# Performance work log

Measured on AMD Instinct MI355X. Metric: run time of the kernel, lower is better.

The kernel has to match this reference:

```python
"""Hybrid diffusion / flow-matching backbone layer over latent tokens with a context prefix.

Inputs:
  x      (BATCH, SEQ, D_MODEL)      noisy latent tokens (flattened GRID_W-wide latent grid)
  c      (BATCH, D_MODEL)           per-sample conditioning vector (timestep + pooled condition)
  ctx    (BATCH, CTX_LEN, D_MODEL)  context tokens (un-noised prefix, no grid, no position)
  c_ctx  (D_MODEL,)                 learned constant modulation vector for context tokens
  per-layer weights stacked on a leading DEPTH axis.
Output:
  latent stream (BATCH, SEQ, D_MODEL).

Per layer (pre-RMSNorm + adaLN shift/scale/gate on every sub-layer):
  1. macaron half-step SwiGLU FFN (residual weight 1/2)
  2. gated parallel token mixer on one normalised input: one combined input projection split into
     branch A (grouped-query attention, per-head RMS QK-norm, 2-D axial rotary on latent tokens;
     latent queries read latent + context keys in one softmax, context queries read context only)
     and branch B (real part of the 2-D DFT over (positions, group channels) for 4 channel groups,
     latent and context as separate sequences); each branch mapped to D_MODEL, merged with per-channel
     sigmoid gates from the input, then one output projection
  3. macaron half-step SwiGLU FFN (residual weight 1/2)
"""
import jax, jax.numpy as jnp
from jax import lax

D_MODEL = 1024
BATCH = 8
SEQ = 2048
DEPTH = 1

GRID_W = 64
CTX_LEN = 256
HEAD_DIM = 128
N_Q_HEADS = D_MODEL // HEAD_DIM
N_KV_HEADS = N_Q_HEADS // 4
GQA_GROUP = N_Q_HEADS // N_KV_HEADS
Q_WIDTH = N_Q_HEADS * HEAD_DIM
KV_WIDTH = N_KV_HEADS * HEAD_DIM
FOURIER_GROUP = 128
N_FOURIER_GROUPS = 4
FOURIER_WIDTH = N_FOURIER_GROUPS * FOURIER_GROUP
N_BRANCHES = 2
IN_WIDTH = Q_WIDTH + 2 * KV_WIDTH + FOURIER_WIDTH + N_BRANCHES * D_MODEL
D_FF = 2816
Q_BLOCK = 128
AXIS_ROPE_DIM = HEAD_DIM // 2
ROPE_THETA = 10000.0
EPS = 1e-6
N_MOD = 9
ATTN_SCALE = HEAD_DIM ** -0.5


def _rmsnorm(t, g):
    t32 = t.astype(jnp.float32)
    r = t32 * lax.rsqrt(jnp.mean(t32 * t32, axis=-1, keepdims=True) + EPS)
    return (r * g.astype(jnp.float32)).astype(t.dtype)


def _modulate(h, shift, scale):
    return h * (1.0 + scale) + shift


def _adaln(cond, w, b):
    return jax.nn.silu(cond) @ w + b


def _swiglu(h, w_in, w_out):
    gate, up = jnp.split(h @ w_in, 2, axis=-1)
    return (jax.nn.silu(gate) * up) @ w_out


def _axial_rope_tables(n_tokens, dtype):
    rows = n_tokens // GRID_W
    row_ids = jnp.repeat(jnp.arange(rows, dtype=jnp.float32), GRID_W)
    col_ids = jnp.tile(jnp.arange(GRID_W, dtype=jnp.float32), rows)
    inv_freq = ROPE_THETA ** (-jnp.arange(0, AXIS_ROPE_DIM, 2, dtype=jnp.float32) / AXIS_ROPE_DIM)
    ang = jnp.concatenate([row_ids[:, None] * inv_freq, col_ids[:, None] * inv_freq], axis=-1)
    return jnp.cos(ang).astype(dtype), jnp.sin(ang).astype(dtype)


def _apply_rope(t, cos, sin):
    t1, t2 = t[..., :AXIS_ROPE_DIM], t[..., AXIS_ROPE_DIM:]
    c, s = cos[None, :, None, :], sin[None, :, None, :]
    return jnp.concatenate([t1 * c - t2 * s, t2 * c + t1 * s], axis=-1)


def _heads_norm(t, n_heads, g):
    b, n = t.shape[:2]
    return _rmsnorm(t.reshape(b, n, n_heads, HEAD_DIM), g)


def _split_in(p):
    q, k, v, f, ga, gf = jnp.split(
        p,
        [Q_WIDTH, Q_WIDTH + KV_WIDTH, Q_WIDTH + 2 * KV_WIDTH,
         Q_WIDTH + 2 * KV_WIDTH + FOURIER_WIDTH,
         Q_WIDTH + 2 * KV_WIDTH + FOURIER_WIDTH + D_MODEL],
        axis=-1)
    return q, k, v, f, ga, gf


def _attend(q, k, v):
    s = jnp.einsum('bqkgd,bskd->bkgqs', q, k).astype(jnp.float32) * ATTN_SCALE
    p = jax.nn.softmax(s, axis=-1).astype(v.dtype)
    return jnp.einsum('bkgqs,bskd->bqkgd', p, v)


def _latent_attention(q, k, v, k_c, v_c):
    b, n = q.shape[:2]
    k_all = jnp.concatenate([k_c, k], axis=1)
    v_all = jnp.concatenate([v_c, v], axis=1)
    n_blk = n // Q_BLOCK
    qb = q.reshape(b, n_blk, Q_BLOCK, N_KV_HEADS, GQA_GROUP, HEAD_DIM)
    qb = jnp.moveaxis(qb, 1, 0)
    out = lax.map(lambda qblk: _attend(qblk, k_all, v_all), qb)
    return jnp.moveaxis(out, 0, 1).reshape(b, n, Q_WIDTH)


def _context_attention(q_c, k_c, v_c):
    b, n = q_c.shape[:2]
    qg = q_c.reshape(b, n, N_KV_HEADS, GQA_GROUP, HEAD_DIM)
    return _attend(qg, k_c, v_c).reshape(b, n, Q_WIDTH)


def _fourier_mix(f):
    b, n = f.shape[:2]
    fg = f.reshape(b, n, N_FOURIER_GROUPS, FOURIER_GROUP).astype(jnp.float32)
    y = jnp.fft.fft2(fg, axes=(1, 3), norm='ortho').real
    return y.reshape(b, n, FOURIER_WIDTH).astype(f.dtype)


def _merge(y_attn, y_four, ga, gf, w_ab, w_fb, w_o):
    merged = jax.nn.sigmoid(ga) * (y_attn @ w_ab) + jax.nn.sigmoid(gf) * (y_four @ w_fb)
    return merged @ w_o


def setup_inputs(seed: int = 0) -> dict:
    key = jax.random.key(seed)
    ks = jax.random.split(key, 20)
    L = DEPTH

    def w(k, shape, fan_in):
        return jax.random.normal(k, shape, jnp.float32) * fan_in ** -0.5

    def gain(k, shape):
        return 1.0 + 0.05 * jax.random.normal(k, shape, jnp.float32)

    return {
        'x': jax.random.normal(ks[0], (BATCH, SEQ, D_MODEL), jnp.float32),
        'c': jax.random.normal(ks[1], (BATCH, D_MODEL), jnp.float32),
        'ctx': jax.random.normal(ks[2], (BATCH, CTX_LEN, D_MODEL), jnp.float32),
        'c_ctx': jax.random.normal(ks[3], (D_MODEL,), jnp.float32),
        'w_ada': w(ks[4], (L, D_MODEL, N_MOD * D_MODEL), D_MODEL),
        'b_ada': 0.02 * jax.random.normal(ks[5], (L, N_MOD * D_MODEL), jnp.float32),
        'norm_ffn1': gain(ks[6], (L, D_MODEL)),
        'w_ffn1_in': w(ks[7], (L, D_MODEL, 2 * D_FF), D_MODEL),
        'w_ffn1_out': w(ks[8], (L, D_FF, D_MODEL), D_FF),
        'norm_mix': gain(ks[9], (L, D_MODEL)),
        'w_in': w(ks[10], (L, D_MODEL, IN_WIDTH), D_MODEL),
        'q_norm': gain(ks[11], (L, HEAD_DIM)),
        'k_norm': gain(ks[12], (L, HEAD_DIM)),
        'w_attn_branch': w(ks[13], (L, Q_WIDTH, D_MODEL), Q_WIDTH),
        'w_fourier_branch': w(ks[14], (L, FOURIER_WIDTH, D_MODEL), FOURIER_WIDTH),
        'w_out': w(ks[15], (L, D_MODEL, D_MODEL), D_MODEL),
        'norm_ffn2': gain(ks[16], (L, D_MODEL)),
        'w_ffn2_in': w(ks[17], (L, D_MODEL, 2 * D_FF), D_MODEL),
        'w_ffn2_out': w(ks[18], (L, D_FF, D_MODEL), D_FF),
    }


def reference(x, c, ctx, c_ctx, w_ada, b_ada, norm_ffn1, w_ffn1_in, w_ffn1_out, norm_mix,
              w_in, q_norm, k_norm, w_attn_branch, w_fourier_branch, w_out, norm_ffn2,
              w_ffn2_in, w_ffn2_out):
    n_lat = x.shape[1]
    cos, sin = _axial_rope_tables(n_lat, x.dtype)
    for i in range(DEPTH):
        last = i == DEPTH - 1
        mod = _adaln(c, w_ada[i], b_ada[i])[:, None, :]
        mod_c = _adaln(c_ctx, w_ada[i], b_ada[i])
        sh1, sc1, g1, sh2, sc2, g2, sh3, sc3, g3 = jnp.split(mod, N_MOD, axis=-1)
        csh1, csc1, cg1, csh2, csc2, cg2, csh3, csc3, cg3 = jnp.split(mod_c, N_MOD, axis=-1)

        x = x + 0.5 * g1 * _swiglu(_modulate(_rmsnorm(x, norm_ffn1[i]), sh1, sc1),
                                   w_ffn1_in[i], w_ffn1_out[i])
        ctx = ctx + 0.5 * cg1 * _swiglu(_modulate(_rmsnorm(ctx, norm_ffn1[i]), csh1, csc1),
                                        w_ffn1_in[i], w_ffn1_out[i])

        h = _modulate(_rmsnorm(x, norm_mix[i]), sh2, sc2)
        hc = _modulate(_rmsnorm(ctx, norm_mix[i]), csh2, csc2)
        q, k, v, f, ga, gf = _split_in(h @ w_in[i])
        q = _apply_rope(_heads_norm(q, N_Q_HEADS, q_norm[i]), cos, sin)
        k = _apply_rope(_heads_norm(k, N_KV_HEADS, k_norm[i]), cos, sin)
        v = v.reshape(v.shape[0], n_lat, N_KV_HEADS, HEAD_DIM)
        if last:
            k_c, v_c = jnp.split(hc @ w_in[i][:, Q_WIDTH:Q_WIDTH + 2 * KV_WIDTH], 2, axis=-1)
        else:
            q_c, k_c, v_c, f_c, ga_c, gf_c = _split_in(hc @ w_in[i])
        k_c = _heads_norm(k_c, N_KV_HEADS, k_norm[i])
        v_c = v_c.reshape(v_c.shape[0], v_c.shape[1], N_KV_HEADS, HEAD_DIM)

        y_attn = _latent_attention(q, k, v, k_c, v_c)
        mix = _merge(y_attn, _fourier_mix(f), ga, gf,
                     w_attn_branch[i], w_fourier_branch[i], w_out[i])
        if not last:
            q_c = _heads_norm(q_c, N_Q_HEADS, q_norm[i])
            mix_c = _merge(_context_attention(q_c, k_c, v_c), _fourier_mix(f_c), ga_c, gf_c,
                           w_attn_branch[i], w_fourier_branch[i], w_out[i])
            ctx = ctx + cg2 * mix_c
            ctx = ctx + 0.5 * cg3 * _swiglu(_modulate(_rmsnorm(ctx, norm_ffn2[i]), csh3, csc3),
                                            w_ffn2_in[i], w_ffn2_out[i])
        x = x + g2 * mix

        x = x + 0.5 * g3 * _swiglu(_modulate(_rmsnorm(x, norm_ffn2[i]), sh3, sc3),
                                   w_ffn2_in[i], w_ffn2_out[i])
    return x
```

## Files before the change

kernel.hip:

```cpp
#include <hip/hip_runtime.h>
#include <hip/hip_cooperative_groups.h>
#include <hip/hip_bf16.h>
#include <cstdio>
#include <cstdint>
namespace cg = cooperative_groups;

#ifndef MK_MULTI
#define MK_MULTI 0
#endif

#define LAS __attribute__((address_space(3)))
typedef unsigned short bf16_t;
typedef short bf16x8 __attribute__((ext_vector_type(8)));
typedef float f32x4 __attribute__((ext_vector_type(4)));
typedef float f32x16 __attribute__((ext_vector_type(16)));
typedef unsigned u32x4 __attribute__((ext_vector_type(4)));
typedef unsigned u32x2 __attribute__((ext_vector_type(2)));
typedef short s16x4 __attribute__((ext_vector_type(4)));

constexpr int DM = 1024, NB = 8, SEQ = 2048, CTXL = 256, NLAT = NB * SEQ, NCTX = NB * CTXL, NTOK = NLAT + NCTX;
constexpr int DFF = 2816, NMOD = 9 * DM, SKV = CTXL + SEQ;
constexpr float EPS = 1e-6f;

constexpr size_t MiB = 1u << 20;
constexpr size_t WS_MOD = 0, WS_ROPE = 384 * 1024, WS_BAR = 512 * 1024, BAR_BYTES = 16384;
constexpr size_t WS_W1IN = 1 * MiB, WS_W1OUT = 12 * MiB, WS_WIN = 18 * MiB, WS_WF = 25 * MiB, WS_WAB = 27 * MiB, WS_WFB = 29 * MiB, WS_WO = 30 * MiB;
constexpr size_t WS_W2IN = 32 * MiB, WS_W2OUT = 43 * MiB, WS_DFT = 49 * MiB, WS_A = 65 * MiB, WS_CTX1 = 101 * MiB, WS_H = 109 * MiB;
constexpr size_t WS_Q = 109 * MiB, WS_K = 141 * MiB, WS_V = 150 * MiB, WS_GA = 159 * MiB, WS_GF = 191 * MiB, WS_FT = 223 * MiB, WS_YF = WS_A, WS_CTX1B = WS_FT, WS_X2 = WS_FT, WS_WFB2 = WS_W1IN, WS_ST3 = WS_CTX1, WS_SW3 = WS_CTX1 + 2 * MiB, WS_END = 255 * MiB;

constexpr int LDS_BYTES = 147456;
constexpr int LDS_MISC = 131072;

__device__ __forceinline__ unsigned cvt_pk_bf16(float lo, float hi) { unsigned r; asm volatile("v_cvt_pk_bf16_f32 %0, %1, %2" : "=v"(r) : "v"(lo), "v"(hi)); return r; }
__device__ __forceinline__ u32x4 pack8(f32x4 a, f32x4 b) { u32x4 w; w.x = cvt_pk_bf16(a[0], a[1]); w.y = cvt_pk_bf16(a[2], a[3]); w.z = cvt_pk_bf16(b[0], b[1]); w.w = cvt_pk_bf16(b[2], b[3]); return w; }
__device__ __forceinline__ void unpack8(u32x4 w, f32x4& a, f32x4& b) {
    a[0] = __uint_as_float(w.x << 16); a[1] = __uint_as_float(w.x & 0xffff0000u); a[2] = __uint_as_float(w.y << 16); a[3] = __uint_as_float(w.y & 0xffff0000u);
    b[0] = __uint_as_float(w.z << 16); b[1] = __uint_as_float(w.z & 0xffff0000u); b[2] = __uint_as_float(w.w << 16); b[3] = __uint_as_float(w.w & 0xffff0000u); }
__device__ __forceinline__ float bf2f(bf16_t v) { return __uint_as_float((unsigned)v << 16); }
__device__ __forceinline__ bf16_t f2bf(float f) { unsigned u = __float_as_uint(f); return (bf16_t)((u + 0x7fffu + ((u >> 16) & 1u)) >> 16); }
__device__ __forceinline__ float sigmoidf_(float v) { return __builtin_amdgcn_rcpf(1.f + __builtin_amdgcn_exp2f(-1.4426950408889634f * v)); }
__device__ __forceinline__ float wave_sum(float v) {
#pragma unroll
    for (int o = 1; o < 64; o <<= 1) v += __shfl_xor(v, o);
    return v;
}

namespace pg8 {
constexpr int BM = 256, BK = 64, HALF = 128, HTB = HALF * BK * 2, STAGE_BYTES = 8 * HTB, NXCD = 8, WGM = 8;
__host__ __device__ __forceinline__ int lds_byte(int r, int c) { const int st = (r >> 4) * 2 + (c >> 5), rr = r & 15, cc = c & 31, ob = rr * 64 + cc * 2; return st * 1024 + (ob ^ (((ob >> 9) & 1) << 5)); }
__host__ __device__ __forceinline__ void stage_rc(int b, int& R, int& C) { const int st = b / 1024, sb = b % 1024, swz = sb ^ (((sb >> 9) & 1) << 5); R = (st >> 1) * 16 + swz / 64; C = (st & 1) * 32 + (swz % 64) / 2; }
__host__ __device__ __forceinline__ int perm32(int rho) { const int n = rho >> 4, i = rho & 15; return 8 * (i >> 2) + 4 * n + (i & 3); }

struct Unit { int pm, pn, sub; };
enum Kind { K_SWIGLU = 0, K_RES = 1, K_INPROJ = 2, K_FTSWAP = 3, K_CTXKV = 4, K_FOUR2 = 5, K_BRA = 6, K_BRB = 7, K_RESC0 = 8, K_RESC1 = 9 };

struct Sched {
    const bf16_t *A0, *A1, *A2, *B0, *B1, *B2; int nM0, nM1, nM2, nN0, nN1, nN2, k0, k1, k2; int n0, n1, n2; int G, c, K, direct; int kt0, kt1, kt2, ko1, ko2;
    static __device__ __forceinline__ int sel3(int sub, int v0, int v1, int v2) { const int m1 = -(int)(sub == 1), m2 = -(int)(sub == 2); return v0 ^ ((v0 ^ v1) & m1) ^ ((v0 ^ v2) & m2); }
    static __device__ __forceinline__ unsigned long long sel3p(int sub, const void* p0, const void* p1, const void* p2) {
        const unsigned long long v0 = (unsigned long long)p0, v1 = (unsigned long long)p1, v2 = (unsigned long long)p2, m1 = -(unsigned long long)(sub == 1), m2 = -(unsigned long long)(sub == 2);
        return v0 ^ ((v0 ^ v1) & m1) ^ ((v0 ^ v2) & m2); }
    __device__ __forceinline__ bool next(int i, Unit& u) const {
        if (direct == 1) { if (i > 0) return false; const int x = c & 7, s = c >> 3; u.sub = s >> 4; u.pm = s & 7; u.pn = 2 * x + ((s >> 3) & 1); return true; }
        if (direct == 2) {
            if (i > 1 || c >= n0) return false; u.sub = i;
            const int nwg = nM0 * nN0; int wgid; { const int q = nwg / NXCD, r = nwg % NXCD, xcd = c % NXCD, off = c / NXCD; wgid = (xcd < r ? xcd * (q + 1) : r * (q + 1) + (xcd - r) * q) + off; }
            const int nig = WGM * nN0, gid = wgid / nig, fm = gid * WGM, gsz = (nM0 - fm) < WGM ? (nM0 - fm) : WGM;
            u.pm = fm + ((wgid % nig) % gsz); u.pn = (wgid % nig) / gsz; return true; }
        const long L = (long)i * G + c;
        if (L >= n0 + n1 + n2) return false;
        const int sub = (L >= n0) + (L >= n0 + n1); u.sub = sub;
        const int l = (int)L - sel3(sub, 0, n0, n0 + n1), nM = sel3(sub, nM0, nM1, nM2), nN = sel3(sub, nN0, nN1, nN2);
        const int nwg = nM * nN; int wgid; { const int q = nwg / NXCD, r = nwg % NXCD, xcd = l % NXCD, off = l / NXCD; wgid = (xcd < r ? xcd * (q + 1) : r * (q + 1) + (xcd - r) * q) + off; }
        const int nig = WGM * nN, gid = wgid / nig, fm = gid * WGM, gsz = (nM - fm) < WGM ? (nM - fm) : WGM;
        u.pm = fm + ((wgid % nig) % gsz); u.pn = (wgid % nig) / gsz; return true;
    }
    __device__ __forceinline__ const char* aptr(const Unit& u) const { return (const char*)sel3p(u.sub, A0, A1, A2) + (size_t)u.pm * (size_t)(512 * K) + 2 * sel3(u.sub, 0, ko1, ko2); }
    __device__ __forceinline__ const char* bptr(const Unit& u) const { return (const char*)sel3p(u.sub, B0, B1, B2) + (size_t)u.pn * (size_t)(512 * K) + 2 * sel3(u.sub, 0, ko1, ko2); }
    __device__ __forceinline__ int ktiles(const Unit& u) const { return sel3(u.sub, kt0, kt1, kt2); }
    __device__ __forceinline__ int kind(const Unit& u) const { return sel3(u.sub, k0, k1, k2); }
};

struct Epi {
    unsigned char* ws; float* out; const float* x; const float* ctx; int res_mode; const float* kg; const float* ng; const LAS float* rs;
    template <bool PERM> __device__ __forceinline__ void run(f32x4 (&acc)[2][2][4][2], const Unit& u, int kind, int wr, int wc, int fr_in, int fq_in) const {
        int fr = fr_in, fq = fq_in; asm volatile("" : "+v"(fr), "+v"(fq));
        const int rowt = u.pm * 256 + wr * 64 + fr;
// ... 62 lines not shown
                else if (pn < 6) { dstb = (bf16_t*)(ws + (pn == 4 ? WS_K : WS_V)); ld = 256; rowadd = 256 * ((u.pm >> 3) + 1); colb = 0; }
                else if (pn < 10) { dstb = (bf16_t*)(ws + WS_GA); ld = DM; rowadd = 0; colb = (pn - 6) * 256; sig = true; }
                else { dstb = (bf16_t*)(ws + WS_GF); ld = DM; rowadd = 0; colb = (pn - 10) * 256; sig = true; }
            } else { dstb = (bf16_t*)(ws + (u.pn == 0 ? WS_K : WS_V)); ld = 256; rowadd = u.pm * (SKV - CTXL); colb = 0; }
#pragma unroll
            for (int ai = 0; ai < 2; ++ai)
#pragma unroll
                for (int m = 0; m < 4; ++m) {
                    const int row = rowt + ai * 128 + m * 16 + rowadd;
#pragma unroll
                    for (int bj = 0; bj < 2; ++bj) { f32x4 a = acc[ai][bj][m][0], b = acc[ai][bj][m][1];
                        if (sig) {
#pragma unroll
                            for (int e = 0; e < 4; ++e) { a[e] = sigmoidf_(a[e]); b[e] = sigmoidf_(b[e]); } }
                        *(u32x4*)(dstb + (size_t)row * ld + colb + bj * 128 + cw) = pack8(a, b); }
                }
            const bool isk = (kind == K_INPROJ) ? (u.pn == 4) : (u.pn == 0);
            if (isk) {
                asm volatile("s_waitcnt vmcnt(0)" ::: "memory"); __builtin_amdgcn_s_barrier(); asm volatile("" ::: "memory");
                const float* rt = (const float*)(ws + WS_ROPE); const bool rope = (kind == K_INPROJ);
                const int lane = fq * 16 + fr, wid = wr * 4 + wc, l16 = lane & 15;
                const f32x4 g1 = *(const f32x4*)(kg + 4 * l16), g2 = *(const f32x4*)(kg + 64 + 4 * l16);
#pragma unroll 4
                for (int it = 0; it < 16; ++it) { const int item = it * 32 + wid * 4 + (lane >> 4), r = item >> 1, hd = item & 1;
                    bf16_t* hp = dstb + (size_t)(u.pm * 256 + r + rowadd) * 256 + hd * 128 + 4 * l16;
                    const u32x2 w1 = *(const u32x2*)hp, w2 = *(const u32x2*)(hp + 64);
                    f32x4 t1 = {__uint_as_float(w1.x << 16), __uint_as_float(w1.x & 0xffff0000u), __uint_as_float(w1.y << 16), __uint_as_float(w1.y & 0xffff0000u)};
                    f32x4 t2 = {__uint_as_float(w2.x << 16), __uint_as_float(w2.x & 0xffff0000u), __uint_as_float(w2.y << 16), __uint_as_float(w2.y & 0xffff0000u)};
                    float ss = (t1[0] * t1[0] + t1[1] * t1[1]) + (t1[2] * t1[2] + t1[3] * t1[3]) + (t2[0] * t2[0] + t2[1] * t2[1]) + (t2[2] * t2[2] + t2[3] * t2[3]);
                    ss += __shfl_xor(ss, 1); ss += __shfl_xor(ss, 2); ss += __shfl_xor(ss, 4); ss += __shfl_xor(ss, 8);
                    const float rstd = 1.0f / sqrtf(ss * (1.0f / 128.0f) + EPS);
                    t1 = t1 * rstd * g1; t2 = t2 * rstd * g2;
                    if (rope) { const int n = ((u.pm & 7) * 256 + r); const int pos = l16 < 8 ? (n >> 6) : (n & 63); const float* rp = rt + 2 * (pos * 32 + ((4 * l16) & 31));
                        const f32x4 c0 = *(const f32x4*)rp, c1 = *(const f32x4*)(rp + 4); f32x4 o1, o2;
                        o1[0] = t1[0] * c0[0] - t2[0] * c0[1]; o2[0] = t2[0] * c0[0] + t1[0] * c0[1]; o1[1] = t1[1] * c0[2] - t2[1] * c0[3]; o2[1] = t2[1] * c0[2] + t1[1] * c0[3];
                        o1[2] = t1[2] * c1[0] - t2[2] * c1[1]; o2[2] = t2[2] * c1[0] + t1[2] * c1[1]; o1[3] = t1[3] * c1[2] - t2[3] * c1[3]; o2[3] = t2[3] * c1[2] + t1[3] * c1[3];
                        t1 = o1; t2 = o2; }
                    u32x2 q1, q2; q1.x = cvt_pk_bf16(t1[0], t1[1]); q1.y = cvt_pk_bf16(t1[2], t1[3]); q2.x = cvt_pk_bf16(t2[0], t2[1]); q2.y = cvt_pk_bf16(t2[2], t2[3]);
                    *(u32x2*)hp = q1; *(u32x2*)(hp + 64) = q2; }
            }
        } else if (kind == K_FTSWAP) {
            bf16_t* FT = (bf16_t*)(ws + WS_FT);
#pragma unroll
            for (int ai = 0; ai < 2; ++ai)
#pragma unroll
                for (int m = 0; m < 4; ++m) {
                    const int j = rowt + ai * 128 + m * 16; const int cs = j >> 9, g = (j >> 7) & 3, mm = j & 127;
#pragma unroll
                    for (int bj = 0; bj < 2; ++bj) { const int t0 = u.pn * 256 + bj * 128 + cw; const int b = t0 >> 11, n = t0 & 2047;
                        *(u32x4*)(FT + ((size_t)((b * 4 + g) * 128 + mm)) * 4096 + cs * 2048 + n) = pack8(acc[ai][bj][m][0], acc[ai][bj][m][1]); }
                }
        } else if (kind == K_FOUR2) {
            bf16_t* YF = (bf16_t*)(ws + WS_YF);
#pragma unroll
            for (int ai = 0; ai < 2; ++ai)
#pragma unroll
                for (int m = 0; m < 4; ++m) {
                    const int k = rowt + ai * 128 + m * 16;
#pragma unroll
                    for (int bj = 0; bj < 2; ++bj) { const int c = u.pn * 256 + bj * 128 + cw; const int b = c >> 9, cc = c & 511;
                        *(u32x4*)(YF + (size_t)(b * SEQ + k) * 1024 + u.sub * 512 + cc) = pack8(acc[ai][bj][m][0], acc[ai][bj][m][1]); }
                }
        } else {
            bf16_t* GA = (bf16_t*)(ws + WS_GA); const bf16_t* GF = (const bf16_t*)(ws + WS_GF);
#pragma unroll
            for (int ai = 0; ai < 2; ++ai) {
                u32x4 ra[4][2], rf[4][2];
#pragma unroll
                for (int m = 0; m < 4; ++m) { const size_t off = (size_t)(rowt + ai * 128 + m * 16) * DM + u.pn * 256 + cw;
#pragma unroll
                    for (int bj = 0; bj < 2; ++bj) { if (kind == K_BRA) { rf[m][bj] = *(const u32x4*)(GF + off + bj * 128); ra[m][bj] = __builtin_nontemporal_load((const u32x4*)(GA + off + bj * 128)); } else { rf[m][bj] = __builtin_nontemporal_load((const u32x4*)(GF + off + bj * 128)); ra[m][bj] = rf[m][bj]; } } }
#pragma unroll
                for (int m = 0; m < 4; ++m) { const size_t off = (size_t)(rowt + ai * 128 + m * 16) * DM + u.pn * 256 + cw;
#pragma unroll
                    for (int bj = 0; bj < 2; ++bj) { f32x4 g0, g1; unpack8(rf[m][bj], g0, g1);
                        if (kind == K_BRA) { f32x4 a0, a1; unpack8(ra[m][bj], a0, a1);
#pragma unroll
                            for (int e = 0; e < 4; ++e) { acc[ai][bj][m][0][e] *= a0[e] * __builtin_amdgcn_rcpf(g0[e]); acc[ai][bj][m][1][e] *= a1[e] * __builtin_amdgcn_rcpf(g1[e]); } }
                        else *(u32x4*)(GA + off + bj * 128) = pack8(g0 * acc[ai][bj][m][0], g1 * acc[ai][bj][m][1]); } }
            }
        }
    }
};

template <bool ALIGN_EPI, bool SP2, bool PERM = true>
__device__ __forceinline__ void gemm_phase(LAS unsigned char* lds, const Sched& S, const Epi& E, const int tid) {
    const int wid = __builtin_amdgcn_readfirstlane(tid >> 6), lane = tid & 63, wr = wid >> 2, wc = wid & 3, fr = lane & 15, fq = lane >> 4;
    const int K = S.K;
    unsigned voffA[2], voffB[2];
#pragma unroll
    for (int i = 0; i < 2; ++i) { int R, C; stage_rc(tid * 16 + i * 8192, R, C); const int Rb = PERM ? ((R & ~31) + perm32(R & 31)) : R;
        voffA[i] = (unsigned)(R * K + C) * 2u; voffB[i] = (unsigned)(Rb * K + C) * 2u; }
    const size_t kstep = (size_t)(BK * 2);
    const size_t hstep = (size_t)HALF * K * 2;
    const unsigned ldsw = (unsigned)wid * 1024u;
    const int aoff = lds_byte(wr * 64 + fr, fq * 8), boff = lds_byte(wc * 32 + fr, fq * 8);
#define PG8_SA(b, h) (((b) * 2 + (h)) * HTB)
#define PG8_SB(b, h) ((4 + (b) * 2 + (h)) * HTB)
#define PG8_STAGE(bufoff, gbase, voff) do { _Pragma("unroll") for (int _i = 0; _i < 2; ++_i) \
        __builtin_amdgcn_global_load_lds((const unsigned*)((const char*)(gbase) + (voff)[_i]), (LAS unsigned*)(lds + (bufoff) + ldsw + _i * 8192), 16, 0, 0); } while (0)
#define PG8_LDA(dst, b, h) do { _Pragma("unroll") for (int m = 0; m < 4; ++m) _Pragma("unroll") for (int k = 0; k < 2; ++k) dst[m][k] = *(const LAS bf16x8*)(lds + PG8_SA(b, h) + aoff + m * 2048 + k * 1024); } while (0)
#define PG8_LDB(dst, b, h) do { _Pragma("unroll") for (int n = 0; n < 2; ++n) _Pragma("unroll") for (int k = 0; k < 2; ++k) dst[n][k] = *(const LAS bf16x8*)(lds + PG8_SB(b, h) + boff + n * 2048 + k * 1024); } while (0)
#define PG8_MMA(ai, bj, At, Bt) do { __builtin_amdgcn_s_setprio(1); _Pragma("unroll") for (int m = 0; m < 4; ++m) _Pragma("unroll") for (int n = 0; n < 2; ++n) _Pragma("unroll") for (int k = 0; k < 2; ++k) \
        acc[ai][bj][m][n] = __builtin_amdgcn_mfma_f32_16x16x32_bf16(Bt[n][k], At[m][k], acc[ai][bj][m][n], 0, 0, 0); __builtin_amdgcn_s_setprio(0); } while (0)
#define PG8_WAIT_V(n) asm volatile("s_waitcnt vmcnt(" #n ")" ::: "memory")
#define PG8_WAIT_L(n) asm volatile("s_waitcnt lgkmcnt(" #n ")" ::: "memory")
#define PG8_BAR __builtin_amdgcn_s_barrier()
#define PG8_SCHED __builtin_amdgcn_sched_barrier(0)
    Unit cur, nxt; int ui = 0;
    if (!S.next(0, cur)) return;
    f32x4 acc[2][2][4][2];
#pragma unroll
    for (int a = 0; a < 2; ++a)
#pragma unroll
        for (int b = 0; b < 2; ++b)
// ... 348 lines not shown
#pragma unroll
            for (int w = 0; w < 8; ++w) s += red[(w * 9 + r) * 64 + col];
            mod[r * NMOD + c0 + col] = s + kp->b_ada[c0 + col]; }
    }
    __syncthreads();
    const int gw = blockIdx.x * 8 + wave, NGW = G * 8;
    if (blockIdx.x == G - 1) {
        float* rt = (float*)(ws + WS_ROPE);
        for (int i = tid; i < 2048; i += 512) { const int pos = i >> 5, j = i & 31; const float invf = powf(10000.0f, -(float)(2 * j) / 64.0f); const float ang = (float)pos * invf;
            rt[2 * i] = cosf(ang); rt[2 * i + 1] = sinf(ang); }
    }
    constexpr int I_1IN = 32 * 88;
    for (int r = (gw + 1152) % NGW; r < I_1IN; r += NGW) { const int kb = r / 88, n0 = (r % 88) * 64; const int isup = n0 >= DFF, j = isup ? n0 - DFF : n0;
        transpose_item(kp->w_ffn1_in, 1024, 2 * DFF, (bf16_t*)(ws + WS_W1IN), kb, n0, 256 * (j >> 7) + (j & 127) + 128 * isup, lane); }
}

__device__ __forceinline__ void late_weights(const Params& kp_, LAS unsigned char* lds, int tid, int lane, int widx, int nw) {
    const Params* kp = &kp_; unsigned char* ws = kp->ws;
    LAS float* tab2048 = (LAS float*)(lds + LDS_MISC);
    LAS float* tab128 = (LAS float*)(lds + LDS_MISC + 8192);
    for (int i = tid; i < 2048; i += 512) tab2048[i] = cospif((float)i * (1.0f / 1024.0f));
    if (tid < 128) tab128[tid] = cospif((float)tid * (1.0f / 64.0f));
    __syncthreads();
    constexpr int I_FOLD = 1024, I_IN = 32 * 64, I_AB = 32 * 16, I_FB = 16 * 16, I_O = 32 * 16, I_1OUT = 88 * 16;
    for (int r = widx; r < I_1OUT; r += nw) { const int kb = r >> 4, n0 = (r & 15) * 64; transpose_item(kp->w_ffn1_out, DFF, 1024, (bf16_t*)(ws + WS_W1OUT), kb, n0, n0, lane); }
    {
        bf16_t* dft = (bf16_t*)(ws + WS_DFT);
        for (int e8 = widx * 64 + lane; e8 < 2048 * 512; e8 += nw * 64) {
            const int k = e8 >> 9, kp0 = (e8 & 511) * 8, cs = kp0 >> 11, n0 = kp0 & 2047; float v[8];
#pragma unroll
            for (int e = 0; e < 8; ++e) { int idx = (k * (n0 + e)) & 2047; if (cs) idx = (idx + 512) & 2047; v[e] = tab2048[idx] * (1.0f / 512.0f); }
            u32x4 o; o.x = cvt_pk_bf16(v[0], v[1]); o.y = cvt_pk_bf16(v[2], v[3]); o.z = cvt_pk_bf16(v[4], v[5]); o.w = cvt_pk_bf16(v[6], v[7]);
            *(u32x4*)(dft + (size_t)e8 * 8) = o;
        }
    }
    for (int r = widx; r < I_FOLD; r += nw) {
        const int jt = r & 7, g = (r >> 3) & 3, kb = r >> 5, k0 = kb * 32;
        const int jj = jt * 32 + (lane & 31), cs = jj >> 7, m = jj & 127, hi = lane >> 5;
        const float* wrow = kp->w_in + (size_t)(k0 + (lane & 31)) * 4096 + 1536 + g * 128 + hi;
        f32x16 acc = {};
#pragma unroll 8
        for (int s2 = 0; s2 < 64; ++s2) { const int c = 2 * s2 + hi; const float a = wrow[2 * s2]; int idx = (c * m) & 127; if (cs) idx = (idx + 96) & 127;
            acc = __builtin_amdgcn_mfma_f32_32x32x2f32(a, tab128[idx], acc, 0, 0, 0); }
        bf16_t* WfT = (bf16_t*)(ws + WS_WF) + (size_t)(cs * 512 + g * 128 + m) * 1024 + k0 + 4 * hi;
#pragma unroll
        for (int q = 0; q < 4; ++q) { u32x2 o; o.x = cvt_pk_bf16(acc[4 * q], acc[4 * q + 1]); o.y = cvt_pk_bf16(acc[4 * q + 2], acc[4 * q + 3]); *(u32x2*)(WfT + 8 * q) = o; }
    }
    for (int r = widx; r < I_IN; r += nw) { const int kb = r >> 6, n0 = (r & 63) * 64; if (n0 < 1536 || n0 >= 2048) transpose_item(kp->w_in, 1024, 4096, (bf16_t*)(ws + WS_WIN), kb, n0, n0 < 1536 ? n0 : n0 - 512, lane); }
    for (int r = widx; r < I_AB; r += nw) { const int kb = r >> 4, n0 = (r & 15) * 64; transpose_item(kp->w_ab, 1024, 1024, (bf16_t*)(ws + WS_WAB), kb, n0, n0, lane); }
    for (int r = widx; r < I_O; r += nw) { const int kb = r >> 4, n0 = (r & 15) * 64; transpose_item(kp->w_out, 1024, 1024, (bf16_t*)(ws + WS_WO), kb, n0, n0, lane); }
}

template <bool LAT_BF> __device__ __forceinline__ void norm_phase(const float* lat, const float* ctxp, const float* ctxp2, int nrows, const float* gain, const float* mod, int sh_off, int sc_off, bf16_t* A, int gw, int NGW, int lane) {
    for (int it = gw; it < nrows; it += NGW) {
        int r = it;
        if (LAT_BF && NGW == 2048 && it < NLAT) { const int j = it >> 11, g = it & 2047, cc = g >> 3, w = g & 7; r = (cc & 7) * 2048 + ((cc >> 3) * 8 + w) + 256 * j; }
        const bool isctx = r >= NLAT; const float* src = isctx ? ctxp + (size_t)(r - NLAT) * DM : lat + (size_t)r * DM; const int mrow = isctx ? 8 : (r >> 11);
        f32x4 v[4]; float ss = 0.f;
#pragma unroll
        for (int j = 0; j < 4; ++j) { if (LAT_BF && !isctx) { const u32x2 w = __builtin_nontemporal_load((const u32x2*)((const bf16_t*)lat + (size_t)r * DM + 4 * lane + 256 * j)); v[j] = (f32x4){__uint_as_float(w.x << 16), __uint_as_float(w.x & 0xffff0000u), __uint_as_float(w.y << 16), __uint_as_float(w.y & 0xffff0000u)}; } else v[j] = __builtin_nontemporal_load((const f32x4*)(src + 4 * lane + 256 * j)); if (isctx && ctxp2) v[j] += *(const f32x4*)(ctxp2 + (size_t)(r - NLAT) * DM + 4 * lane + 256 * j); ss += (v[j][0] * v[j][0] + v[j][1] * v[j][1]) + (v[j][2] * v[j][2] + v[j][3] * v[j][3]); }
        const float rstd = 1.0f / sqrtf(wave_sum(ss) * (1.0f / DM) + EPS);
        const float* mp = mod + mrow * NMOD;
#pragma unroll
        for (int j = 0; j < 4; ++j) { const int c = 4 * lane + 256 * j; const f32x4 g = *(const f32x4*)(gain + c), sh = *(const f32x4*)(mp + sh_off + c), sc = *(const f32x4*)(mp + sc_off + c);
            const f32x4 o = (v[j] * rstd) * g * (sc + 1.0f) + sh; u32x2 w; w.x = cvt_pk_bf16(o[0], o[1]); w.y = cvt_pk_bf16(o[2], o[3]);
            *(u32x2*)(A + (size_t)r * DM + c) = w; }
    }
}

__device__ __forceinline__ void fix_head(bf16_t* hp, const float* g, const float* ropetab, int n, bool rope, int lane) {
    float t1 = bf2f(hp[lane]), t2 = bf2f(hp[lane + 64]);
    const float rstd = 1.0f / sqrtf(wave_sum(t1 * t1 + t2 * t2) * (1.0f / 128.0f) + EPS);
    t1 = t1 * rstd * g[lane]; t2 = t2 * rstd * g[lane + 64];
    float o1 = t1, o2 = t2;
    if (rope) { const int pos = lane < 32 ? (n >> 6) : (n & 63); const float c = ropetab[2 * (pos * 32 + (lane & 31))], s = ropetab[2 * (pos * 32 + (lane & 31)) + 1]; o1 = t1 * c - t2 * s; o2 = t2 * c + t1 * s; }
    hp[lane] = f2bf(o1); hp[lane + 64] = f2bf(o2);
}
__device__ __forceinline__ void fixup_phase(unsigned char* ws, const float* q_norm, const float* k_norm, int gw, int NGW, int lane) {
    bf16_t* Q = (bf16_t*)(ws + WS_Q); bf16_t* Kb = (bf16_t*)(ws + WS_K); const float* rt = (const float*)(ws + WS_ROPE);
    for (int r = gw; r < NTOK; r += NGW) {
        if (r < NLAT) { const int b = r >> 11, n = r & 2047;
            for (int h = 0; h < 8; ++h) fix_head(Q + (size_t)r * DM + h * 128, q_norm, rt, n, true, lane);
            for (int h = 0; h < 2; ++h) fix_head(Kb + (size_t)(b * SKV + CTXL + n) * 256 + h * 128, k_norm, rt, n, true, lane);
        } else { const int rc = r - NLAT, b = rc >> 8, n = rc & 255;
            for (int h = 0; h < 2; ++h) fix_head(Kb + (size_t)(b * SKV + n) * 256 + h * 128, k_norm, rt, 0, false, lane); }
    }
}

constexpr int NSTEPS = 15;
__host__ __device__ constexpr bool sync_after(int st) { return !(st == 7 || st == 9); }

__global__ void __launch_bounds__(512, 2) mk_fwd(Params p) {
    extern __shared__ __attribute__((aligned(16))) unsigned char lds_raw[];
    LAS unsigned char* lds = (LAS unsigned char*)lds_raw;
    const int G = gridDim.x, c = blockIdx.x, NGW = G * 8;
    const int lo = p.st_lo, hi = p.st_hi;
    unsigned char* const ws = p.ws;
    const float* const mod = (const float*)(ws + WS_MOD);
    bf16_t* const Abuf = (bf16_t*)(ws + WS_A);
#define IN(k) (lo <= (k) && (k) < hi)
    volatile LAS unsigned* bst = (volatile LAS unsigned*)(lds + LDS_MISC + 12288);
    if (threadIdx.x < 2) bst[threadIdx.x] = 0u;
    __syncthreads();
    XcdBarrier gbar; gbar.bar = (unsigned*)(ws + WS_BAR); gbar.x = 0; gbar.st = bst;
    if (hi - lo > 1) gbar = xcd_barrier_post((unsigned*)(ws + WS_BAR), bst);
    if (hi < 0) cg::this_grid().sync();
#define SEAM(k) do { if (IN(k) && IN((k) + 1)) { if (sync_after(k)) xcd_barrier(gbar); else { __syncthreads(); } } } while (0)
#define TIDS() int tid = threadIdx.x; asm volatile("" : "+v"(tid)); const int lane = tid & 63, wave = __builtin_amdgcn_readfirstlane(tid >> 6), gw = c * 8 + wave; (void)lane; (void)gw
#define GEMM1P(PRM, KK, a, b, nm, nn, kd, rm) do { const pg8::Sched S{(a), nullptr, nullptr, (b), nullptr, nullptr, (nm), 1, 1, (nn), 1, 1, (kd), (kd), (kd), (nm) * (nn), 0, 0, G, c, (KK), 0, (KK) / 64, (KK) / 64, (KK) / 64, 0, 0}; \
// ... 11 lines not shown
    SEAM(2);
    if (IN(3)) { TIDS();
        const bf16_t* Hc = (const bf16_t*)(ws + WS_H) + (size_t)NLAT * DFF;
        const pg8::Sched S{(const bf16_t*)(ws + WS_H), Hc, Hc, (const bf16_t*)(ws + WS_W1OUT), (const bf16_t*)(ws + WS_W1OUT), (const bf16_t*)(ws + WS_W1OUT),
                           64, 8, 8, 4, 4, 4, pg8::K_RES, pg8::K_RESC0, pg8::K_RESC1, 256, 32, 32, G, c, DFF, 0, 44, 22, 22, 0, DFF / 2};
        const pg8::Epi E{ws, p.out, p.x, p.ctx, 0, p.k_norm, p.norm_ffn2, (const LAS float*)(lds + LDS_MISC)}; pg8::gemm_phase<true, true>(lds, S, E, tid); }
    SEAM(3);
    if (IN(4)) { TIDS(); norm_phase<true>(p.out, (const float*)(ws + WS_CTX1), (const float*)(ws + WS_CTX1B), NTOK, p.norm_mix, mod, 3 * DM, 4 * DM, Abuf, gw, NGW, lane); }
    SEAM(4);
    if (IN(5)) { TIDS();
        const pg8::Sched S{Abuf, (const bf16_t*)(ws + WS_WF), Abuf + (size_t)NLAT * DM, (const bf16_t*)(ws + WS_WIN), Abuf, (const bf16_t*)(ws + WS_WIN) + (size_t)1024 * DM,
                           64, 4, 8, 14, 64, 2, pg8::K_INPROJ, pg8::K_FTSWAP, pg8::K_CTXKV, 64 * 14, 256, 16, G, c, 1024, 0, 16, 16, 16, 0, 0};
        const pg8::Epi E{ws, p.out, p.x, p.ctx, 0, p.k_norm, p.norm_ffn2, (const LAS float*)(lds + LDS_MISC)}; pg8::gemm_phase<true, true>(lds, S, E, tid);
        if (G == 256 && c >= 144) {
            int t2 = threadIdx.x; asm volatile("" : "+v"(t2)); const int lane = t2 & 63;
            const int w2 = (c - 144) * 8 + __builtin_amdgcn_readfirstlane(t2 >> 6), nw2 = 112 * 8;
            for (int r = w2; r < 32 * 88; r += nw2) { const int kb = r / 88, n0 = (r % 88) * 64; const int isup = n0 >= DFF, j = isup ? n0 - DFF : n0;
                transpose_item(p.w_ffn2_in, 1024, 2 * DFF, (bf16_t*)(ws + WS_W2IN), kb, n0, 256 * (j >> 7) + (j & 127) + 128 * isup, lane); }
            for (int r = w2; r < 88 * 16; r += nw2) { const int kb = r >> 4, n0 = (r & 15) * 64; transpose_item(p.w_ffn2_out, DFF, 1024, (bf16_t*)(ws + WS_W2OUT), kb, n0, n0, lane); }
            for (int r = w2; r < 2 * 16 * 16; r += nw2) { const int hf = r >> 8, q = r & 255, kb = q >> 4, n0 = (q & 15) * 64;
                transpose_item(p.w_fb, 512, 1024, (bf16_t*)(ws + WS_WFB2) + hf * 512, kb, n0, n0, lane, 1024); }
        } }
    if (IN(5) && IN(7)) xcd_barrier(gbar);
    if (IN(7)) { TIDS();
        const pg8::Sched S{(const bf16_t*)(ws + WS_DFT), (const bf16_t*)(ws + WS_DFT), nullptr, (const bf16_t*)(ws + WS_FT), (const bf16_t*)(ws + WS_FT), nullptr, 8, 8, 1, 16, 16, 1, pg8::K_FOUR2, pg8::K_FOUR2, pg8::K_FOUR2, 128, 128, 0, G, c, 4096, 1, 32, 32, 32, 2048, 0};
        const pg8::Epi E{ws, p.out, p.x, p.ctx, 0, p.k_norm, p.norm_ffn2, (const LAS float*)(lds + LDS_MISC)}; pg8::gemm_phase<true, true>(lds, S, E, tid); }
    SEAM(7);
    if (IN(8)) { TIDS();
        const int x = c & 7, s = c >> 3; const int j0 = 2 * s; int nj = 2; asm volatile("" : "+s"(nj));
#pragma unroll 1
        for (int i = 0; i < nj; ++i) { const int j = j0 + i, kvh = j >> 5, h = kvh * 4 + ((j >> 3) & 3), qb = j & 7;
            att::bf16* Qb = (att::bf16*)(ws + WS_Q) + (size_t)(x * SEQ + qb * 256) * DM + h * 128;
            const att::bf16* Kh = (const att::bf16*)(ws + WS_K) + (size_t)x * SKV * 256 + kvh * 128;
            const att::bf16* Vh = (const att::bf16*)(ws + WS_V) + (size_t)x * SKV * 256 + kvh * 128;
            const int tu = tid;
            att::attn_unit(Qb, Kh, Vh, Qb, SKV, (char*)lds_raw, tu, p.q_norm, (const float*)(ws + WS_ROPE), qb * 256); }
        {
            int t2 = threadIdx.x; asm volatile("" : "+v"(t2)); const int ln = t2 & 63, wv = __builtin_amdgcn_readfirstlane(t2 >> 6);
            const bf16_t* W2 = (const bf16_t*)(ws + WS_W2IN); float* sw3 = (float*)(ws + WS_SW3);
            for (int n = c * 8 + wv; n < 2 * DFF; n += NGW) {
                const u32x4 w0 = *(const u32x4*)(W2 + (size_t)n * DM + 8 * ln), w1 = *(const u32x4*)(W2 + (size_t)n * DM + 512 + 8 * ln);
                f32x4 a0, a1, a2, a3; unpack8(w0, a0, a1); unpack8(w1, a2, a3);
#pragma unroll
                for (int b = 0; b < 8; ++b) { const float* sh = mod + b * NMOD + 6 * DM + 8 * ln;
                    const f32x4 s0 = *(const f32x4*)sh, s1 = *(const f32x4*)(sh + 4), s2 = *(const f32x4*)(sh + 512), s3 = *(const f32x4*)(sh + 516);
                    const f32x4 pr = a0 * s0 + a1 * s1 + a2 * s2 + a3 * s3; const float d = wave_sum((pr[0] + pr[1]) + (pr[2] + pr[3]));
                    if (ln == 0) sw3[b * (2 * DFF) + n] = d; }
            }
        }
    }
    SEAM(8);
    if (IN(9)) { TIDS();
        const pg8::Sched S{(const bf16_t*)(ws + WS_Q), (const bf16_t*)(ws + WS_YF), nullptr, (const bf16_t*)(ws + WS_WAB), (const bf16_t*)(ws + WS_WFB2), nullptr,
                           64, 64, 1, 4, 4, 1, pg8::K_BRA, pg8::K_BRB, pg8::K_BRB, 256, 256, 0, G, c, 1024, 2, 16, 16, 16, 0, 0};
        const pg8::Epi E{ws, p.out, p.x, p.ctx, 0, p.k_norm, p.norm_ffn2, (const LAS float*)(lds + LDS_MISC)}; pg8::gemm_phase<true, true>(lds, S, E, tid); }
    SEAM(9);
    SEAM(10);
    if (IN(11)) { TIDS(); GEMM1(1024, (const bf16_t*)(ws + WS_GA), (const bf16_t*)(ws + WS_WO), 64, 4, pg8::K_RES, 1); }
    if (IN(11) && IN(13)) xcd_barrier(gbar);
    if (IN(13)) { TIDS();
        {
            LAS float* rs = (LAS float*)(lds + LDS_MISC); const float* st3 = (const float*)(ws + WS_ST3) + (size_t)(c & 7) * 2048 * 16;
            for (int r = tid; r < 2048; r += 512) { const f32x4* sp = (const f32x4*)(st3 + (size_t)r * 16); const f32x4 q = (sp[0] + sp[1]) + (sp[2] + sp[3]);
                rs[r] = 1.0f / sqrtf(((q[0] + q[1]) + (q[2] + q[3])) * (1.0f / DM) + EPS); }
            __syncthreads();
        }
        GEMM1(1024, Abuf, (const bf16_t*)(ws + WS_W2IN), 64, 22, pg8::K_SWIGLU, 3); }
    SEAM(13);
    if (IN(14)) { TIDS(); GEMM1(DFF, (const bf16_t*)(ws + WS_H), (const bf16_t*)(ws + WS_W2OUT), 64, 4, pg8::K_RES, 2); }
#undef IN
#undef SEAM
#undef TIDS
#undef GEMM1
#undef GEMM1P
}

extern "C" void kernel_launch(void* const* d_in, const int* in_sizes, int n_in, void* d_out, int out_size, void* d_ws, size_t ws_size, hipStream_t stream) {
    static int grid = 0;
    if (grid == 0) {
        if (n_in != 19 || out_size != NLAT * DM || ws_size < WS_END) { fprintf(stderr, "kernel_launch: unexpected shapes (n_in %d out %d ws %zu)\n", n_in, out_size, ws_size); grid = -1; return; }
        int dev = 0, cus = 0, per_cu = 0;
        hipGetDevice(&dev); hipDeviceGetAttribute(&cus, hipDeviceAttributeMultiprocessorCount, dev);
        if (hipFuncSetAttribute((const void*)mk_fwd, hipFuncAttributeMaxDynamicSharedMemorySize, LDS_BYTES) != hipSuccess) { fprintf(stderr, "kernel_launch: hipFuncSetAttribute failed\n"); grid = -1; return; }
        hipOccupancyMaxActiveBlocksPerMultiprocessor(&per_cu, (const void*)mk_fwd, 512, LDS_BYTES);
        (void)hipGetLastError();
        if (cus != 256 || per_cu < 1) fprintf(stderr, "kernel_launch: note: cus %d per_cu %d (built for 256 x 1)\n", cus, per_cu);
        grid = 256;
    }
    if (grid < 0) return;
    Params p{};
    const float** pp = (const float**)&p;
    for (int i = 0; i < 19; ++i) pp[i] = (const float*)d_in[i];
    p.out = (float*)d_out; p.ws = (unsigned char*)d_ws;
    if (hipMemsetAsync((char*)d_ws + WS_BAR, 0, BAR_BYTES, stream) != hipSuccess) { fprintf(stderr, "kernel_launch: memset failed\n"); return; }
#if MK_MULTI
    int lo = 0;
    for (int st = 0; st < NSTEPS; ++st) {
        if (sync_after(st) || st == NSTEPS - 1) { p.st_lo = lo; p.st_hi = st + 1; hipLaunchKernelGGL(mk_fwd, dim3(grid), dim3(512), LDS_BYTES, stream, p); lo = st + 1; }
    }
#else
    p.st_lo = 0; p.st_hi = NSTEPS;
    void* args[] = {&p};
    hipError_t e = hipLaunchCooperativeKernel((const void*)mk_fwd, dim3(grid), dim3(512), args, LDS_BYTES, stream);
    if (e != hipSuccess) fprintf(stderr, "cooperative launch failed: %s\n", hipGetErrorString(e));
#endif
}
```

Measured before the change: 1.216 ms.

## Combine split-K Fourier halves via flag handoff instead of separate buffer reduction

In the second Fourier GEMM epilogue, the sub==0 half writes its partial result with write-through stores, then bumps a per-tile counter. The sub==1 half spins on that counter (with a bounded timeout), reads the partial, adds its own accumulator and writes the combined output. This is meant to remove a later pass that merges the two halves, at the cost of spin-waiting and a dependence on both halves being co-scheduled. A schedule parameter in the branch GEMM drops from 16 to 8 to match, and a row-permutation remap is removed from the norm phase.

```diff
diff --git a/kernel.hip b/kernel.hip
--- a/kernel.hip
+++ b/kernel.hip
@@ -23,7 +23,7 @@
 constexpr float EPS = 1e-6f;
 
 constexpr size_t MiB = 1u << 20;
-constexpr size_t WS_MOD = 0, WS_ROPE = 384 * 1024, WS_BAR = 512 * 1024, BAR_BYTES = 16384;
+constexpr size_t WS_MOD = 0, WS_ROPE = 384 * 1024, WS_BAR = 512 * 1024, WS_CNT = WS_BAR + 16384, BAR_BYTES = 16384 + 65536;
 constexpr size_t WS_W1IN = 1 * MiB, WS_W1OUT = 12 * MiB, WS_WIN = 18 * MiB, WS_WF = 25 * MiB, WS_WAB = 27 * MiB, WS_WFB = 29 * MiB, WS_WO = 30 * MiB;
 constexpr size_t WS_W2IN = 32 * MiB, WS_W2OUT = 43 * MiB, WS_DFT = 49 * MiB, WS_A = 65 * MiB, WS_CTX1 = 101 * MiB, WS_H = 109 * MiB;
 constexpr size_t WS_Q = 109 * MiB, WS_K = 141 * MiB, WS_V = 150 * MiB, WS_GA = 159 * MiB, WS_GF = 191 * MiB, WS_FT = 223 * MiB, WS_YF = WS_A, WS_CTX1B = WS_FT, WS_X2 = WS_FT, WS_WFB2 = WS_W1IN, WS_ST3 = WS_CTX1, WS_SW3 = WS_CTX1 + 2 * MiB, WS_END = 255 * MiB;
@@ -33,6 +33,9 @@
 
 __device__ __forceinline__ unsigned cvt_pk_bf16(float lo, float hi) { unsigned r; asm volatile("v_cvt_pk_bf16_f32 %0, %1, %2" : "=v"(r) : "v"(lo), "v"(hi)); return r; }
 __device__ __forceinline__ u32x4 pack8(f32x4 a, f32x4 b) { u32x4 w; w.x = cvt_pk_bf16(a[0], a[1]); w.y = cvt_pk_bf16(a[2], a[3]); w.z = cvt_pk_bf16(b[0], b[1]); w.w = cvt_pk_bf16(b[2], b[3]); return w; }
+__device__ __forceinline__ void st16_wt(void* p, u32x4 v) {
+    asm volatile("global_store_dwordx4 %0, %1, off sc1\n\ts_nop 1" :: "v"(p), "v"(v) : "memory");
+}
 __device__ __forceinline__ void unpack8(u32x4 w, f32x4& a, f32x4& b) {
     a[0] = __uint_as_float(w.x << 16); a[1] = __uint_as_float(w.x & 0xffff0000u); a[2] = __uint_as_float(w.y << 16); a[3] = __uint_as_float(w.y & 0xffff0000u);
     b[0] = __uint_as_float(w.z << 16); b[1] = __uint_as_float(w.z & 0xffff0000u); b[2] = __uint_as_float(w.w << 16); b[3] = __uint_as_float(w.w & 0xffff0000u); }
@@ -201,15 +204,38 @@
                 }
         } else if (kind == K_FOUR2) {
             bf16_t* YF = (bf16_t*)(ws + WS_YF);
-#pragma unroll
-            for (int ai = 0; ai < 2; ++ai)
-#pragma unroll
-                for (int m = 0; m < 4; ++m) {
-                    const int k = rowt + ai * 128 + m * 16;
-#pragma unroll
-                    for (int bj = 0; bj < 2; ++bj) { const int c = u.pn * 256 + bj * 128 + cw; const int b = c >> 9, cc = c & 511;
-                        *(u32x4*)(YF + (size_t)(b * SEQ + k) * 1024 + u.sub * 512 + cc) = pack8(acc[ai][bj][m][0], acc[ai][bj][m][1]); }
+            unsigned* flag = (unsigned*)(ws + WS_CNT) + (size_t)(u.pm * 16 + u.pn) * 64;
+            const int lane = fq * 16 + fr, wid = wr * 4 + wc;
+            if (u.sub == 0) {
+#pragma unroll
+                for (int ai = 0; ai < 2; ++ai)
+#pragma unroll
+                    for (int m = 0; m < 4; ++m) { const int k = rowt + ai * 128 + m * 16;
+#pragma unroll
+                        for (int bj = 0; bj < 2; ++bj) { const int c = u.pn * 256 + bj * 128 + cw; const int b = c >> 9, cc = c & 511;
+                            st16_wt(YF + (size_t)(b * SEQ + k) * 1024 + 512 + cc, pack8(acc[ai][bj][m][0], acc[ai][bj][m][1])); } }
+                asm volatile("s_waitcnt vmcnt(0)" ::: "memory");
+                if (lane == 0) __hip_atomic_fetch_add(flag, 1u, __ATOMIC_RELAXED, __HIP_MEMORY_SCOPE_AGENT);
+            } else {
+                if (wid == 0) { unsigned sp = 0;
+                    while ((unsigned)__builtin_amdgcn_readfirstlane(__hip_atomic_load(flag, __ATOMIC_RELAXED, __HIP_MEMORY_SCOPE_AGENT)) < 8u) { __builtin_amdgcn_s_sleep(2); if (++sp > (1u << 13)) break; }
+                    __builtin_amdgcn_fence(__ATOMIC_ACQUIRE, "agent"); asm volatile("s_waitcnt vmcnt(0)" ::: "memory"); }
+                asm volatile("" ::: "memory"); __builtin_amdgcn_s_barrier(); asm volatile("" ::: "memory");
+#pragma unroll
+                for (int ai = 0; ai < 2; ++ai) {
+                    u32x4 pc[4][2];
+#pragma unroll
+                    for (int m = 0; m < 4; ++m) { const int k = rowt + ai * 128 + m * 16;
+#pragma unroll
+                        for (int bj = 0; bj < 2; ++bj) { const int c = u.pn * 256 + bj * 128 + cw; const int b = c >> 9, cc = c & 511;
+                            pc[m][bj] = __builtin_nontemporal_load((const u32x4*)(YF + (size_t)(b * SEQ + k) * 1024 + 512 + cc)); } }
+#pragma unroll
+                    for (int m = 0; m < 4; ++m) { const int k = rowt + ai * 128 + m * 16;
+#pragma unroll
+                        for (int bj = 0; bj < 2; ++bj) { const int c = u.pn * 256 + bj * 128 + cw; const int b = c >> 9, cc = c & 511; f32x4 p0, p1; unpack8(pc[m][bj], p0, p1);
+                            *(u32x4*)(YF + (size_t)(b * SEQ + k) * 1024 + cc) = pack8(p0 + acc[ai][bj][m][0], p1 + acc[ai][bj][m][1]); } }
                 }
+            }
         } else {
             bf16_t* GA = (bf16_t*)(ws + WS_GA); const bf16_t* GF = (const bf16_t*)(ws + WS_GF);
 #pragma unroll
@@ -664,9 +690,7 @@
 }
 
 template <bool LAT_BF> __device__ __forceinline__ void norm_phase(const float* lat, const float* ctxp, const float* ctxp2, int nrows, const float* gain, const float* mod, int sh_off, int sc_off, bf16_t* A, int gw, int NGW, int lane) {
-    for (int it = gw; it < nrows; it += NGW) {
-        int r = it;
-        if (LAT_BF && NGW == 2048 && it < NLAT) { const int j = it >> 11, g = it & 2047, cc = g >> 3, w = g & 7; r = (cc & 7) * 2048 + ((cc >> 3) * 8 + w) + 256 * j; }
+    for (int r = gw; r < nrows; r += NGW) {
         const bool isctx = r >= NLAT; const float* src = isctx ? ctxp + (size_t)(r - NLAT) * DM : lat + (size_t)r * DM; const int mrow = isctx ? 8 : (r >> 11);
         f32x4 v[4]; float ss = 0.f;
 #pragma unroll
@@ -784,7 +808,7 @@
     SEAM(8);
     if (IN(9)) { TIDS();
         const pg8::Sched S{(const bf16_t*)(ws + WS_Q), (const bf16_t*)(ws + WS_YF), nullptr, (const bf16_t*)(ws + WS_WAB), (const bf16_t*)(ws + WS_WFB2), nullptr,
-                           64, 64, 1, 4, 4, 1, pg8::K_BRA, pg8::K_BRB, pg8::K_BRB, 256, 256, 0, G, c, 1024, 2, 16, 16, 16, 0, 0};
+                           64, 64, 1, 4, 4, 1, pg8::K_BRA, pg8::K_BRB, pg8::K_BRB, 256, 256, 0, G, c, 1024, 2, 16, 8, 16, 0, 0};
         const pg8::Epi E{ws, p.out, p.x, p.ctx, 0, p.k_norm, p.norm_ffn2, (const LAS float*)(lds + LDS_MISC)}; pg8::gemm_phase<true, true>(lds, S, E, tid); }
     SEAM(9);
     SEAM(10);
```

Result: no change. 1.211 ms (-0.4%).
